# Performance work log

Measured on AMD Instinct MI355X. Metric: run time of the kernel, lower is better.

The kernel has to match this reference:

```python
"""Interleaved hybrid decoder trunk: 4 pre-RMSNorm residual layers cycling three causal token mixers.

Layer i uses token mixer (i mod 3) and is followed by a SwiGLU FFN:
  0: short gated convolution (LFM2-style)  y = W_out(B * conv3(C * h)), with [B|C|h] = x W_in
  1: Griffin recurrent block: GeLU gate branch * RG-LRU(conv4(x W_x)), associative scan over positions
  2: multi-head latent attention (DeepSeek-V3 style) with QK-norm and a shared decoupled rotary key
  3: short gated convolution (own parameters)
Inputs:  x (BATCH, SEQ, D_MODEL) float32, positions (BATCH, SEQ) int32, plus parameters
         stacked per mixer type (leading dim = number of layers using that mixer) or per layer.
Output:  residual stream (BATCH, SEQ, D_MODEL).
"""
import math
import jax, jax.numpy as jnp
from jax import lax

D_MODEL = 1024
BATCH = 8
SEQ = 4096
DEPTH = 4

N_MIXERS = 3
N_CONV_LAYERS = (DEPTH + 2) // 3
N_LRU_LAYERS = (DEPTH + 1) // 3
N_MLA_LAYERS = DEPTH // 3

CONV_WIDTH = 3

LRU_WIDTH = 1280
LRU_BLOCKS = 10
LRU_BLOCK_W = LRU_WIDTH // LRU_BLOCKS
LRU_CONV_WIDTH = 4
LRU_C = 8.0

MLA_HEADS = 8
Q_LORA_RANK = 384
KV_LORA_RANK = 256
QK_NOPE_DIM = 128
QK_ROPE_DIM = 64
V_HEAD_DIM = 128
ROPE_THETA = 10000.0
Q_BLOCK = 128

D_FF = ((8 * D_MODEL // 3 + 255) // 256) * 256

NORM_EPS = 1e-6


def rms_norm(x, g):
    xf = x.astype(jnp.float32)
    y = xf * lax.rsqrt(jnp.mean(xf * xf, axis=-1, keepdims=True) + NORM_EPS)
    return (y * g.astype(jnp.float32)).astype(x.dtype)


def causal_depthwise_conv(x, w):
    width, ch = w.shape
    return lax.conv_general_dilated(
        x, w[:, None, :].astype(x.dtype), window_strides=(1,),
        padding=[(width - 1, 0)], dimension_numbers=('NWC', 'WIO', 'NWC'),
        feature_group_count=ch)


def short_conv_mixer(xn, w_in, w_conv, w_out):
    b_gate, c_gate, h = jnp.split(xn @ w_in, 3, axis=-1)
    y = b_gate * causal_depthwise_conv(c_gate * h, w_conv)
    return y @ w_out


def rg_lru(xs, wa, ba, wx, bx, lam):
    bsz, seq, width = xs.shape
    xb = xs.reshape(bsz, seq, LRU_BLOCKS, LRU_BLOCK_W)
    r = jax.nn.sigmoid(jnp.einsum('bsnd,nde->bsne', xb, wa) + ba).reshape(bsz, seq, width)
    i = jax.nn.sigmoid(jnp.einsum('bsnd,nde->bsne', xb, wx) + bx).reshape(bsz, seq, width)
    log_a = LRU_C * r.astype(jnp.float32) * jax.nn.log_sigmoid(lam.astype(jnp.float32))
    a = jnp.exp(log_a)
    mult = jnp.sqrt(-jnp.expm1(2.0 * log_a))
    b = mult * (i * xs).astype(jnp.float32)

    def combine(left, right):
        a_l, b_l = left
        a_r, b_r = right
        return a_l * a_r, a_r * b_l + b_r

    _, h = lax.associative_scan(combine, (a, b), axis=1)
    return h.astype(xs.dtype)


def recurrent_mixer(xn, w_in, conv_w, conv_b, gate_a_w, gate_a_b, gate_x_w, gate_x_b, lam, w_out):
    gate_branch, rec_branch = jnp.split(xn @ w_in, 2, axis=-1)
    gate = jax.nn.gelu(gate_branch, approximate=True)
    rec = causal_depthwise_conv(rec_branch, conv_w) + conv_b
    h = rg_lru(rec, gate_a_w, gate_a_b, gate_x_w, gate_x_b, lam)
    return (gate * h) @ w_out


def apply_rope(t, cos, sin):
    half = t.shape[-1] // 2
    tf = t.astype(jnp.float32)
    t1, t2 = tf[..., :half], tf[..., half:]
    return jnp.concatenate([t1 * cos - t2 * sin, t2 * cos + t1 * sin], axis=-1).astype(t.dtype)


def mla_mixer(xn, cos, sin, w_down, q_norm, kv_norm, w_uq, w_ukv,
              qn_norm, qr_norm, kn_norm, kr_norm, w_o):
    bsz, seq, _ = xn.shape
    c = xn @ w_down
    c_q = c[..., :Q_LORA_RANK]
    c_kv = c[..., Q_LORA_RANK:Q_LORA_RANK + KV_LORA_RANK]
    k_rope = c[..., Q_LORA_RANK + KV_LORA_RANK:]

    q = (rms_norm(c_q, q_norm) @ w_uq).reshape(bsz, seq, MLA_HEADS, QK_NOPE_DIM + QK_ROPE_DIM)
    kv = (rms_norm(c_kv, kv_norm) @ w_ukv).reshape(bsz, seq, MLA_HEADS, QK_NOPE_DIM + V_HEAD_DIM)
    q_nope = rms_norm(q[..., :QK_NOPE_DIM], qn_norm)
    q_rope = apply_rope(rms_norm(q[..., QK_NOPE_DIM:], qr_norm), cos[:, :, None, :], sin[:, :, None, :])
    k_nope = rms_norm(kv[..., :QK_NOPE_DIM], kn_norm)
    v = kv[..., QK_NOPE_DIM:]
    k_rope = apply_rope(rms_norm(k_rope, kr_norm), cos, sin)

    scale = 1.0 / math.sqrt(QK_NOPE_DIM + QK_ROPE_DIM)
    n_blk = seq // Q_BLOCK

    def to_blocks(t):
        return t.reshape(bsz, n_blk, Q_BLOCK, *t.shape[2:]).transpose(1, 0, 2, 3, 4)

    k_idx = jnp.arange(seq)

    def attend(args):
        qn_b, qr_b, start = args
        s = (jnp.einsum('bqhd,bkhd->bhqk', qn_b, k_nope)
             + jnp.einsum('bqhr,bkr->bhqk', qr_b, k_rope)).astype(jnp.float32) * scale
        q_idx = start + jnp.arange(Q_BLOCK)
        mask = k_idx[None, :] <= q_idx[:, None]
        s = jnp.where(mask, s, jnp.finfo(jnp.float32).min)
        p = jax.nn.softmax(s, axis=-1).astype(v.dtype)
        return jnp.einsum('bhqk,bkhd->bqhd', p, v)

    starts = jnp.arange(n_blk, dtype=jnp.int32) * Q_BLOCK
    o = lax.map(attend, (to_blocks(q_nope), to_blocks(q_rope), starts))
    o = o.transpose(1, 0, 2, 3, 4).reshape(bsz, seq, MLA_HEADS * V_HEAD_DIM)
    return o @ w_o


def swiglu_ffn(xn, w_gu, w_down):
    gate, up = jnp.split(xn @ w_gu, 2, axis=-1)
    return (jax.nn.silu(gate) * up) @ w_down


def setup_inputs(seed: int = 0) -> dict:
    key = jax.random.key(seed)
    ks = iter(jax.random.split(key, 40))
    f32 = jnp.float32
    res = (2 * DEPTH) ** -0.5

    def nrm(shape, scale):
        return jax.random.normal(next(ks), shape, f32) * scale

    def gain(shape):
        return 1.0 + 0.05 * jax.random.normal(next(ks), shape, f32)

    x = jax.random.normal(next(ks), (BATCH, SEQ, D_MODEL), f32)
    offset = jax.random.randint(next(ks), (BATCH, 1), 0, 1024, dtype=jnp.int32)
    positions = offset + jnp.arange(SEQ, dtype=jnp.int32)[None, :]

    mix_norm = gain((DEPTH, D_MODEL))

    nA = N_CONV_LAYERS
    conv_w_in = nrm((nA, D_MODEL, 3 * D_MODEL), D_MODEL ** -0.5)
    conv_w = nrm((nA, CONV_WIDTH, D_MODEL), CONV_WIDTH ** -0.5)
    conv_w_out = nrm((nA, D_MODEL, D_MODEL), D_MODEL ** -0.5 * res)

    nB = N_LRU_LAYERS
    lru_w_in = nrm((nB, D_MODEL, 2 * LRU_WIDTH), D_MODEL ** -0.5)
    lru_conv_w = nrm((nB, LRU_CONV_WIDTH, LRU_WIDTH), LRU_CONV_WIDTH ** -0.5)
    lru_conv_b = nrm((nB, LRU_WIDTH), 0.01)
    lru_gate_a_w = nrm((nB, LRU_BLOCKS, LRU_BLOCK_W, LRU_BLOCK_W), LRU_BLOCK_W ** -0.5)
    lru_gate_a_b = nrm((nB, LRU_BLOCKS, LRU_BLOCK_W), 0.01)
    lru_gate_x_w = nrm((nB, LRU_BLOCKS, LRU_BLOCK_W, LRU_BLOCK_W), LRU_BLOCK_W ** -0.5)
    lru_gate_x_b = nrm((nB, LRU_BLOCKS, LRU_BLOCK_W), 0.01)
    a0 = jax.random.uniform(next(ks), (nB, LRU_WIDTH), f32, 0.9, 0.999)
    lru_lambda = jnp.log(a0) - jnp.log1p(-a0)
    lru_w_out = nrm((nB, LRU_WIDTH, D_MODEL), LRU_WIDTH ** -0.5 * res)

    nC = N_MLA_LAYERS
    mla_w_down = nrm((nC, D_MODEL, Q_LORA_RANK + KV_LORA_RANK + QK_ROPE_DIM), D_MODEL ** -0.5)
    mla_q_norm = gain((nC, Q_LORA_RANK))
    mla_kv_norm = gain((nC, KV_LORA_RANK))
    mla_w_uq = nrm((nC, Q_LORA_RANK, MLA_HEADS * (QK_NOPE_DIM + QK_ROPE_DIM)), Q_LORA_RANK ** -0.5)
    mla_w_ukv = nrm((nC, KV_LORA_RANK, MLA_HEADS * (QK_NOPE_DIM + V_HEAD_DIM)), KV_LORA_RANK ** -0.5)
    mla_qn_norm = gain((nC, QK_NOPE_DIM))
    mla_qr_norm = gain((nC, QK_ROPE_DIM))
    mla_kn_norm = gain((nC, QK_NOPE_DIM))
    mla_kr_norm = gain((nC, QK_ROPE_DIM))
    mla_w_o = nrm((nC, MLA_HEADS * V_HEAD_DIM, D_MODEL), (MLA_HEADS * V_HEAD_DIM) ** -0.5 * res)

    ffn_norm = gain((DEPTH, D_MODEL))
    ffn_w_gu = nrm((DEPTH, D_MODEL, 2 * D_FF), D_MODEL ** -0.5)
    ffn_w_down = nrm((DEPTH, D_FF, D_MODEL), D_FF ** -0.5 * res)

    return {'x': x, 'positions': positions, 'mix_norm': mix_norm,
            'conv_w_in': conv_w_in, 'conv_w': conv_w, 'conv_w_out': conv_w_out,
            'lru_w_in': lru_w_in, 'lru_conv_w': lru_conv_w, 'lru_conv_b': lru_conv_b,
            'lru_gate_a_w': lru_gate_a_w, 'lru_gate_a_b': lru_gate_a_b,
            'lru_gate_x_w': lru_gate_x_w, 'lru_gate_x_b': lru_gate_x_b,
            'lru_lambda': lru_lambda, 'lru_w_out': lru_w_out,
            'mla_w_down': mla_w_down, 'mla_q_norm': mla_q_norm, 'mla_kv_norm': mla_kv_norm,
            'mla_w_uq': mla_w_uq, 'mla_w_ukv': mla_w_ukv,
            'mla_qn_norm': mla_qn_norm, 'mla_qr_norm': mla_qr_norm,
            'mla_kn_norm': mla_kn_norm, 'mla_kr_norm': mla_kr_norm, 'mla_w_o': mla_w_o,
            'ffn_norm': ffn_norm, 'ffn_w_gu': ffn_w_gu, 'ffn_w_down': ffn_w_down}


def reference(x, positions, mix_norm, conv_w_in, conv_w, conv_w_out,
              lru_w_in, lru_conv_w, lru_conv_b, lru_gate_a_w, lru_gate_a_b,
              lru_gate_x_w, lru_gate_x_b, lru_lambda, lru_w_out,
              mla_w_down, mla_q_norm, mla_kv_norm, mla_w_uq, mla_w_ukv,
              mla_qn_norm, mla_qr_norm, mla_kn_norm, mla_kr_norm, mla_w_o,
              ffn_norm, ffn_w_gu, ffn_w_down):
    inv_freq = ROPE_THETA ** (-jnp.arange(0, QK_ROPE_DIM, 2, dtype=jnp.float32) / QK_ROPE_DIM)
    angle = positions.astype(jnp.float32)[..., None] * inv_freq
    cos, sin = jnp.cos(angle), jnp.sin(angle)

    h = x
    for i in range(DEPTH):
        kind, j = i % N_MIXERS, i // N_MIXERS
        xn = rms_norm(h, mix_norm[i])
        if kind == 0:
            y = short_conv_mixer(xn, conv_w_in[j], conv_w[j], conv_w_out[j])
        elif kind == 1:
            y = recurrent_mixer(xn, lru_w_in[j], lru_conv_w[j], lru_conv_b[j],
                                lru_gate_a_w[j], lru_gate_a_b[j], lru_gate_x_w[j],
                                lru_gate_x_b[j], lru_lambda[j], lru_w_out[j])
        else:
            y = mla_mixer(xn, cos, sin, mla_w_down[j], mla_q_norm[j], mla_kv_norm[j],
                          mla_w_uq[j], mla_w_ukv[j], mla_qn_norm[j], mla_qr_norm[j],
                          mla_kn_norm[j], mla_kr_norm[j], mla_w_o[j])
        h = h + y
        h = h + swiglu_ffn(rms_norm(h, ffn_norm[i]), ffn_w_gu[i], ffn_w_down[i])
    return h
```

## Files before the change

### kernel.hip

```cpp
#include <hip/hip_runtime.h>
#include <hip/hip_cooperative_groups.h>
#include <cstdio>
namespace cg = cooperative_groups;

#define LAS __attribute__((address_space(3)))
typedef unsigned short bf16_t;
typedef short bf16x8 __attribute__((ext_vector_type(8)));
typedef short s16x4 __attribute__((ext_vector_type(4)));
typedef float f32x2 __attribute__((ext_vector_type(2)));
typedef float f32x4 __attribute__((ext_vector_type(4)));
typedef float f32x16 __attribute__((ext_vector_type(16)));
typedef unsigned u32x2 __attribute__((ext_vector_type(2)));
typedef unsigned u32x4 __attribute__((ext_vector_type(4)));
typedef __bf16 bf2_t __attribute__((ext_vector_type(2)));

#define PROBE_OP (-1)
#define PROBE_SYNCS 0
#define PROBE_P0 0
constexpr int T = 32768, DM = 1024, SEQ = 4096, NBATCH = 8, DFF = 2816, LW = 1280;
constexpr int NTHREADS = 512;
constexpr float EPS = 1e-6f;
constexpr size_t MiB = 1ull << 20;
constexpr size_t OFF_WCIN = 0;
constexpr size_t OFF_WCOUT = 12 * MiB;
constexpr size_t OFF_WLIN = 16 * MiB;
constexpr size_t OFF_WLG = 21 * MiB;
constexpr size_t OFF_WLOUT = 22 * MiB + MiB / 4;
constexpr size_t OFF_WMD = 24 * MiB + 3 * MiB / 4;
constexpr size_t OFF_WUQ = 26 * MiB + MiB / 4;
constexpr size_t OFF_WUKV = 27 * MiB + 3 * MiB / 8;
constexpr size_t OFF_WO = 28 * MiB + 3 * MiB / 8;
constexpr size_t OFF_WGU = 31 * MiB;
constexpr size_t OFF_WDN = 75 * MiB;
constexpr size_t OFF_HB = 97 * MiB;
constexpr size_t OFF_SSQ = 161 * MiB;
constexpr size_t OFF_CL = OFF_SSQ + 11ull * T * 4;
constexpr size_t OFF_BAR = OFF_CL + 8192;
constexpr size_t OFF_R = 163 * MiB;
constexpr size_t OFF_ACT = OFF_R;
constexpr size_t OFF_U = OFF_R, OFF_BG = OFF_R + 64 * MiB, OFF_Y = OFF_R + 128 * MiB;
constexpr size_t OFF_GATE = OFF_R, OFF_RECB = OFF_R + 80 * MiB, OFF_XS = OFF_R + 160 * MiB, OFF_LA = OFF_R + 240 * MiB, OFF_CARRY = OFF_R + 320 * MiB;
constexpr size_t OFF_CBUF = OFF_R, OFF_OBUF = OFF_R, OFF_QB = OFF_R + 64 * MiB, OFF_KVB = OFF_R + 160 * MiB, OFF_KR = OFF_R + 288 * MiB;
constexpr size_t WS_NEED = OFF_R + 326 * MiB;

struct Params { const void* in[28]; float* out; unsigned char* ws; };
typedef const void* kptr_t;
typedef const __attribute__((address_space(4))) kptr_t* KA;
#define P_IN(i) (ka[(i)])
#define P_OUT ((float*)ka[28])
// ... 115 lines not shown
    PG8_WAIT_V(0);
    if (wr == 0) PG8_BAR;
    PG8_BAR;
#undef PG8_SA
#undef PG8_SB
#undef PG8_STAGE
#undef PG8_LDA
#undef PG8_LDB
#undef PG8_MMA
#undef PG8_WAIT_V
#undef PG8_WAIT_L
#undef PG8_BAR
#undef PG8_SCHED
}
}

struct EP {
    bf16_t* o0; bf16_t* o1; const void* q2; void* q3; void* q4; const void* q5;
    int ld0, ld1, split, mode, type; float inv_dim;
};
#define EP_RS(p) ((const float*)(p).q2)
#define EP_SSQ0(p) ((float*)(p).q3)
#define EP_SSQ1(p) ((float*)(p).q4)
#define EP_RESID(p) ((const float*)(p).q2)
#define EP_FOUT(p) ((float*)(p).q4)
#define EP_XS(p) ((const bf16_t*)(p).q2)
#define EP_BA(p) ((const float*)(p).q3)
#define EP_BX(p) ((const float*)(p).q4)
#define EP_CL(p) ((const float*)(p).q5)
__device__ __forceinline__ void load_rstd(const EP& p, int row0, float (&rstd)[2][4]) {
#pragma unroll
    for (int ai = 0; ai < 2; ++ai)
#pragma unroll
        for (int m = 0; m < 4; ++m) rstd[ai][m] = rsqrtf(EP_RS(p)[row0 + ai * 128 + m * 16] * p.inv_dim + EPS);
}
__device__ __forceinline__ u32x4 pack8(const f32x4 a, const f32x4 b) { u32x4 w; w.x = pk_bf16(a[0], a[1]); w.y = pk_bf16(a[2], a[3]); w.z = pk_bf16(b[0], b[1]); w.w = pk_bf16(b[2], b[3]); return w; }

struct EpiAll {
    static constexpr bool PERM = true;
    EP p;
    __device__ __forceinline__ void operator()(const f32x4 (&acc)[2][2][4][2], const pg8::Unit& u, int wr, int wc, int fr, int fq) const {
        const int row0 = u.pm * 256 + wr * 64 + fr;
        if (p.type == 0) {
            float rstd[2][4]; load_rstd(p, row0, rstd);
            if (u.pn < p.split) {
                const int col = u.pn * 128 + wc * 32 + fq * 8;
#pragma unroll
                for (int ai = 0; ai < 2; ++ai)
#pragma unroll
                    for (int m = 0; m < 4; ++m) {
                        const float r = rstd[ai][m];
                        f32x4 v[2];
#pragma unroll
                        for (int n = 0; n < 2; ++n) {
                            const f32x4 g = acc[ai][0][m][n] * r, uu = acc[ai][1][m][n] * r;
                            if (p.mode == 0) {
#pragma unroll
                                for (int j = 0; j < 4; ++j) v[n][j] = g[j] * fast_sigmoid(g[j]) * uu[j];
                            } else v[n] = g * uu;
                        }
                        *(u32x4*)(p.o0 + (size_t)(row0 + ai * 128 + m * 16) * p.ld0 + col) = pack8(v[0], v[1]);
                    }
            } else {
                const int col = (u.pn - p.split) * 256 + wc * 32 + fq * 8;
#pragma unroll
                for (int ai = 0; ai < 2; ++ai)
#pragma unroll
// ... 9 lines not shown
            const bool second = u.pn >= p.split;
            bf16_t* ob = second ? p.o1 : p.o0; const int ld = second ? p.ld1 : p.ld0;
            const int col = (second ? u.pn - p.split : u.pn) * 256 + wc * 32 + fq * 8;
            const bool gelu = (p.mode == 1) && !second;
#pragma unroll
            for (int ai = 0; ai < 2; ++ai)
#pragma unroll
                for (int m = 0; m < 4; ++m) {
                    const float r = rstd[ai][m]; const int row = row0 + ai * 128 + m * 16;
                    float sq[2];
#pragma unroll
                    for (int bj = 0; bj < 2; ++bj) {
                        f32x4 v0 = acc[ai][bj][m][0] * r, v1 = acc[ai][bj][m][1] * r;
                        if (gelu) {
#pragma unroll
                            for (int j = 0; j < 4; ++j) {
                                const float a = v0[j], b = v1[j];
                                v0[j] = a * fast_sigmoid(1.5957691216f * (a + 0.044715f * a * a * a));
                                v1[j] = b * fast_sigmoid(1.5957691216f * (b + 0.044715f * b * b * b));
                            }
                        }
                        sq[bj] = (v0[0] * v0[0] + v0[1] * v0[1]) + (v0[2] * v0[2] + v0[3] * v0[3]) + (v1[0] * v1[0] + v1[1] * v1[1]) + (v1[2] * v1[2] + v1[3] * v1[3]);
                        *(u32x4*)(ob + (size_t)row * ld + col + bj * 128) = pack8(v0, v1);
                    }
                    if (p.mode == 2) {
                        float s = (u.pn == 2) ? sq[0] : sq[0] + sq[1];
                        s += __shfl_xor(s, 16); s += __shfl_xor(s, 32);
                        if (fq == 0) atomicAdd((u.pn == 0 ? EP_SSQ0(p) : EP_SSQ1(p)) + row, s);
                    }
                }
        } else if (p.type == 2) {
            const int col0 = u.pn * 256 + wc * 32 + 8 * fq;
#pragma unroll
            for (int ai = 0; ai < 2; ++ai)
#pragma unroll
                for (int m = 0; m < 4; ++m) {
                    const int row = row0 + ai * 128 + m * 16; const size_t off = (size_t)row * DM + col0;
                    float s = 0.f;
#pragma unroll
                    for (int bj = 0; bj < 2; ++bj) {
                        const f32x4 b0 = *(const f32x4*)(EP_RESID(p) + off + bj * 128), b1 = *(const f32x4*)(EP_RESID(p) + off + bj * 128 + 4);
                        const f32x4 o0 = b0 + acc[ai][bj][m][0], o1 = b1 + acc[ai][bj][m][1];
                        *(f32x4*)(EP_FOUT(p) + off + bj * 128) = o0; *(f32x4*)(EP_FOUT(p) + off + bj * 128 + 4) = o1;
                        *(u32x4*)(p.o0 + off + bj * 128) = pack8(o0, o1);
                        s += (o0[0] * o0[0] + o0[1] * o0[1]) + (o0[2] * o0[2] + o0[3] * o0[3]) + (o1[0] * o1[0] + o1[1] * o1[1]) + (o1[2] * o1[2] + o1[3] * o1[3]);
                    }
                    s += __shfl_xor(s, 16); s += __shfl_xor(s, 32);
                    if (fq == 0) atomicAdd(EP_SSQ0(p) + row, s);
                    asm volatile("" ::: "memory");
                }
        } else {
            const int col = u.pn * 128 + wc * 32 + fq * 8;
#pragma unroll
            for (int n = 0; n < 2; ++n) {
                const f32x4 ba = *(const f32x4*)(EP_BA(p) + col + 4 * n), bx = *(const f32x4*)(EP_BX(p) + col + 4 * n), cl = *(const f32x4*)(EP_CL(p) + col + 4 * n);
#pragma unroll
                for (int ai = 0; ai < 2; ++ai)
#pragma unroll
                    for (int m = 0; m < 4; ++m) {
                        const size_t off = (size_t)(row0 + ai * 128 + m * 16) * LW + col + 4 * n;
                        const u32x2 xw = *(const u32x2*)(EP_XS(p) + off);
                        const float xv[4] = {bf_lo(xw.x), bf_hi(xw.x), bf_lo(xw.y), bf_hi(xw.y)};
                        f32x4 la, bb;
#pragma unroll
                        for (int j = 0; j < 4; ++j) {
                            const float r = fast_sigmoid(acc[ai][0][m][n][j] + ba[j]), ig = fast_sigmoid(acc[ai][1][m][n][j] + bx[j]);
                            const float l = r * cl[j];
                            const float a2 = __builtin_amdgcn_exp2f(2.0f * l);
                            la[j] = l; bb[j] = sqrtf(fmaxf(1.0f - a2, 0.f)) * ig * xv[j];
                        }
                        u32x2 w0, w1; w0.x = pk_bf16(la[0], la[1]); w0.y = pk_bf16(la[2], la[3]); w1.x = pk_bf16(bb[0], bb[1]); w1.y = pk_bf16(bb[2], bb[3]);
                        *(u32x2*)(p.o0 + off) = w0;
                        *(u32x2*)(p.o1 + off) = w1;
                    }
            }
        }
    }
};

struct Job { const float* src; int K, ldsrc; bf16_t* dst; int ndst; const float* gain; int perm; };
__device__ __forceinline__ int src_col(int perm, int n0, int nsrc) {
    const int tile = n0 >> 8, r = n0 & 255;
    if (perm == 1) return r < 128 ? 128 * tile + r : DFF + 128 * tile + (r - 128);
    if (perm == 2) return tile < 8 ? (r < 128 ? 1024 + 128 * tile + r : 2048 + 128 * tile + (r - 128)) : (tile - 8) * 256 + r;
    if (perm == 3) return n0 < 256 ? 384 + n0 : (n0 < 640 ? n0 - 256 : (n0 == 640 ? 640 : -1));
    return n0 < nsrc ? n0 : -1;
}
__device__ __forceinline__ void get_job(KA ka, int j, Job& jb) {
    unsigned char* const ws = P_WS;
    const float* mixn = (const float*)P_IN(2); const float* ffnn = (const float*)P_IN(25);
        if (j < 2) { jb = Job{(const float*)P_IN(3) + (size_t)j * DM * 3072, DM, 3072, (bf16_t*)(ws + OFF_WCIN) + (size_t)j * 3072 * DM, 3072, mixn + (j == 0 ? 0 : 3) * DM, 2}; }
    else if (j < 4) { const int i = j - 2; jb = Job{(const float*)P_IN(5) + (size_t)i * DM * DM, DM, DM, (bf16_t*)(ws + OFF_WCOUT) + (size_t)i * DM * DM, DM, nullptr, 0}; }
    else if (j == 4) jb = Job{(const float*)P_IN(6), DM, 2 * LW, (bf16_t*)(ws + OFF_WLIN), 2 * LW, mixn + 1 * DM, 0};
    else if (j == 5) jb = Job{(const float*)P_IN(14), LW, DM, (bf16_t*)(ws + OFF_WLOUT), DM, nullptr, 0};
    else if (j == 6) jb = Job{(const float*)P_IN(15), DM, 704, (bf16_t*)(ws + OFF_WMD), 768, mixn + 2 * DM, 3};
    else if (j == 7) jb = Job{(const float*)P_IN(18), 384, 1536, (bf16_t*)(ws + OFF_WUQ), 1536, (const float*)P_IN(16), 0};
    else if (j == 8) jb = Job{(const float*)P_IN(19), 256, 2048, (bf16_t*)(ws + OFF_WUKV), 2048, (const float*)P_IN(17), 0};
    else if (j == 9) jb = Job{(const float*)P_IN(24), DM, DM, (bf16_t*)(ws + OFF_WO), DM, nullptr, 0};
    else if (j < 14) { const int i = j - 10; jb = Job{(const float*)P_IN(26) + (size_t)i * DM * 2 * DFF, DM, 2 * DFF, (bf16_t*)(ws + OFF_WGU) + (size_t)i * 2 * DFF * DM, 2 * DFF, ffnn + i * DM, 1}; }
    else { const int i = j - 14; jb = Job{(const float*)P_IN(27) + (size_t)i * DFF * DM, DFF, DM, (bf16_t*)(ws + OFF_WDN) + (size_t)i * DM * DFF, DM, nullptr, 0}; }
}
__device__ void phase0(KA ka, LAS unsigned char* lds) {
    unsigned char* const ws = P_WS;
    const int tid = otid(), G = ogrid(), bx = obid(), lane = tid & 63, wid = tid >> 6;
    { float* z = (float*)(ws + OFF_SSQ) + T; const int n = 10 * T; for (int i = bx * NTHREADS + tid; i < n; i += G * NTHREADS) z[i] = 0.f; }
    if (bx == 0) { unsigned* bw = (unsigned*)(ws + OFF_BAR); for (int i = tid; i < 3456; i += NTHREADS) bw[i] = 0u; }
    if (bx == 0) { const float* lam = (const float*)P_IN(13); float* cl = (float*)(ws + OFF_CL); for (int c = tid; c < LW; c += NTHREADS) cl[c] = -8.0f * 1.4426950408889634f * log1pf(expf(-lam[c])); }
// ... 56 lines not shown
        }
    }
}
__device__ void conv4_phase(KA ka) {
    unsigned char* const ws = P_WS;
    const bf16_t* R = (const bf16_t*)(ws + OFF_RECB); bf16_t* XS = (bf16_t*)(ws + OFF_XS);
    const float* cw = (const float*)P_IN(7); const float* cb = (const float*)P_IN(8);
    const int nitem = (T / 16) * 160;
    const int gstride = ogrid() * NTHREADS;
    for (int id = obid() * NTHREADS + otid(); id < nitem; id += gstride) {
        const int cgp = id % 160, rc = id / 160, c0 = cgp * 8, t0 = rc * 16;
        float w0[8], w1[8], w2[8], w3[8], bs[8], x3[8], x2[8], x1[8];
#pragma unroll
        for (int j = 0; j < 8; ++j) { w0[j] = cw[c0 + j]; w1[j] = cw[LW + c0 + j]; w2[j] = cw[2 * LW + c0 + j]; w3[j] = cw[3 * LW + c0 + j]; bs[j] = cb[c0 + j]; x3[j] = 0.f; x2[j] = 0.f; x1[j] = 0.f; }
        if ((t0 & (SEQ - 1)) != 0) {
            const u32x4 a = *(const u32x4*)(R + (size_t)(t0 - 3) * LW + c0), b = *(const u32x4*)(R + (size_t)(t0 - 2) * LW + c0), c = *(const u32x4*)(R + (size_t)(t0 - 1) * LW + c0);
            x3[0] = bf_lo(a.x); x3[1] = bf_hi(a.x); x3[2] = bf_lo(a.y); x3[3] = bf_hi(a.y); x3[4] = bf_lo(a.z); x3[5] = bf_hi(a.z); x3[6] = bf_lo(a.w); x3[7] = bf_hi(a.w);
            x2[0] = bf_lo(b.x); x2[1] = bf_hi(b.x); x2[2] = bf_lo(b.y); x2[3] = bf_hi(b.y); x2[4] = bf_lo(b.z); x2[5] = bf_hi(b.z); x2[6] = bf_lo(b.w); x2[7] = bf_hi(b.w);
            x1[0] = bf_lo(c.x); x1[1] = bf_hi(c.x); x1[2] = bf_lo(c.y); x1[3] = bf_hi(c.y); x1[4] = bf_lo(c.z); x1[5] = bf_hi(c.z); x1[6] = bf_lo(c.w); x1[7] = bf_hi(c.w);
        }
#pragma unroll 4
        for (int r = 0; r < 16; ++r) {
            const size_t off = (size_t)(t0 + r) * LW + c0;
            const u32x4 a = *(const u32x4*)(R + off);
            const float xc[8] = {bf_lo(a.x), bf_hi(a.x), bf_lo(a.y), bf_hi(a.y), bf_lo(a.z), bf_hi(a.z), bf_lo(a.w), bf_hi(a.w)};
            float y[8];
#pragma unroll
            for (int j = 0; j < 8; ++j) { y[j] = bs[j] + w0[j] * x3[j] + w1[j] * x2[j] + w2[j] * x1[j] + w3[j] * xc[j]; x3[j] = x2[j]; x2[j] = x1[j]; x1[j] = xc[j]; }
            u32x4 w; w.x = pk_bf16(y[0], y[1]); w.y = pk_bf16(y[2], y[3]); w.z = pk_bf16(y[4], y[5]); w.w = pk_bf16(y[6], y[7]);
            *(u32x4*)(XS + off) = w;
        }
    }
}
__device__ void scan1_phase(KA ka) {
    unsigned char* const ws = P_WS;
    const unsigned* LA = (const unsigned*)(ws + OFF_LA); const unsigned* BB = (const unsigned*)(ws + OFF_RECB);
    f32x2* CA = (f32x2*)(ws + OFF_CARRY); f32x2* CH = CA + NBATCH * 64 * 640;
    const int nitem = NBATCH * 64 * 640;
    const int gstride = ogrid() * NTHREADS;
    for (int id = obid() * NTHREADS + otid(); id < nitem; id += gstride) {
        const int cp = id % 640, bj = id / 640;
        const size_t base = (size_t)bj * 64 * 640 + cp;
        float s0 = 0.f, s1 = 0.f, h0 = 0.f, h1 = 0.f;
#pragma unroll 8
        for (int t = 0; t < 64; ++t) {
            const unsigned l = LA[base + (size_t)t * 640], b = BB[base + (size_t)t * 640];
            const float l0 = bf_lo(l), l1 = bf_hi(l);
            s0 += l0; s1 += l1;
            h0 = __builtin_amdgcn_exp2f(l0) * h0 + bf_lo(b); h1 = __builtin_amdgcn_exp2f(l1) * h1 + bf_hi(b);
        }
        CA[id] = (f32x2){s0, s1}; CH[id] = (f32x2){h0, h1};
    }
}
__device__ void scan2_phase(KA ka) {
    unsigned char* const ws = P_WS;
    const unsigned* LA = (const unsigned*)(ws + OFF_LA); const unsigned* BB = (const unsigned*)(ws + OFF_RECB); unsigned* GT = (unsigned*)(ws + OFF_GATE);
    const f32x2* CA = (const f32x2*)(ws + OFF_CARRY); const f32x2* CH = CA + NBATCH * 64 * 640;
    const int nitem = NBATCH * 64 * 640;
    const int gstride = ogrid() * NTHREADS;
    for (int id = obid() * NTHREADS + otid(); id < nitem; id += gstride) {
        const int cp = id % 640, bj = id / 640, j = bj & 63, b0 = bj - j;
        float h0 = 0.f, h1 = 0.f;
        for (int jj = 0; jj < j; ++jj) { const f32x2 a = CA[(size_t)(b0 + jj) * 640 + cp], hh = CH[(size_t)(b0 + jj) * 640 + cp];
            h0 = __builtin_amdgcn_exp2f(a.x) * h0 + hh.x; h1 = __builtin_amdgcn_exp2f(a.y) * h1 + hh.y; }
        const size_t base = (size_t)bj * 64 * 640 + cp;
#pragma unroll 8
        for (int t = 0; t < 64; ++t) {
            const size_t o = base + (size_t)t * 640;
            const unsigned l = LA[o], b = BB[o], g = GT[o];
            h0 = __builtin_amdgcn_exp2f(bf_lo(l)) * h0 + bf_lo(b); h1 = __builtin_amdgcn_exp2f(bf_hi(l)) * h1 + bf_hi(b);
            GT[o] = pk_bf16(bf_lo(g) * h0, bf_hi(g) * h1);
        }
    }
}
__device__ void prep_phase(KA ka) {
    unsigned char* const ws = P_WS;
    const int tid = otid(), lane = tid & 63, wid = tid >> 6, G = ogrid(), bx = obid();
    bf16_t* QB = (bf16_t*)(ws + OFF_QB); bf16_t* KVB = (bf16_t*)(ws + OFF_KVB); bf16_t* KR = (bf16_t*)(ws + OFF_KR); const bf16_t* CB = (const bf16_t*)(ws + OFF_CBUF);
    const int* pos = (const int*)P_IN(1);
    const float* qn = (const float*)P_IN(20); const float* qr = (const float*)P_IN(21); const float* kn = (const float*)P_IN(22); const float* kr = (const float*)P_IN(23);
    const float QS = 0.07216878364870322f * 1.4426950408889634f;
    const float qn0 = qn[2 * lane], qn1 = qn[2 * lane + 1], kn0 = kn[2 * lane], kn1 = kn[2 * lane + 1], qrg = qr[lane], krg = kr[lane];
    const float inv_freq = exp2f(-(float)(lane & 31) * (13.287712379549449f / 32.0f));
    for (int t = bx * 8 + wid; t < T; t += G * 8) {
        const float ang = (float)pos[t] * inv_freq;
        const float nrev = rintf(ang * 0.15915494309189535f);
        float rr = fmaf(-nrev, 6.2831854820251465f, ang); rr = fmaf(-nrev, -1.7484556000744883e-07f, rr);
        const float sn = __sinf(rr), cs = __cosf(rr);
        {
            const float x = bf1(CB[(size_t)t * 768 + 640 + lane]);
            const float rstd = rsqrtf(wave_sum(x * x) * (1.0f / 64.0f) + EPS);
            const float xr = x * rstd * krg, pr = __shfl_xor(xr, 32);
            const float o = lane < 32 ? xr * cs - pr * sn : xr * cs + pr * sn;
            KR[(size_t)t * 64 + lane] = (bf16_t)(pk_bf16(o, 0.f) & 0xffffu);
        }
#pragma unroll 2
        for (int h = 0; h < 8; ++h) {
            unsigned* qp = (unsigned*)(QB + (size_t)t * 1536 + h * 192) + lane;
            const unsigned qw = *qp; const float q0 = bf_lo(qw), q1 = bf_hi(qw);
            bf16_t* qrp = QB + (size_t)t * 1536 + h * 192 + 128 + lane; const float xq = bf1(*qrp);
            unsigned* kp = (unsigned*)(KVB + (size_t)t * 2048 + h * 256) + lane;
            const unsigned kw = *kp; const float k0 = bf_lo(kw), k1 = bf_hi(kw);
            const float rq = rsqrtf(wave_sum(q0 * q0 + q1 * q1) * (1.0f / 128.0f) + EPS) * QS;
            const float rk = rsqrtf(wave_sum(k0 * k0 + k1 * k1) * (1.0f / 128.0f) + EPS);
            const float rqr = rsqrtf(wave_sum(xq * xq) * (1.0f / 64.0f) + EPS);
            *qp = pk_bf16(q0 * rq * qn0, q1 * rq * qn1);
            *kp = pk_bf16(k0 * rk * kn0, k1 * rk * kn1);
            const float xr = xq * rqr * qrg, pr = __shfl_xor(xr, 32);
            const float o = (lane < 32 ? xr * cs - pr * sn : xr * cs + pr * sn) * QS;
            *qrp = (bf16_t)(pk_bf16(o, 0.f) & 0xffffu);
        }
    }
}

constexpr int KP = 400, VP = 320, KBUF = 64 * KP, VBUF = 64 * VP;
__device__ __forceinline__ int crow(int r, int hi) { return (r & 3) + 8 * (r >> 2) + 4 * hi; }
__device__ void attn_phase(KA ka, LAS unsigned char* lds) {
    unsigned char* const ws = P_WS;
    const int tid = otid(), lane = tid & 63, w = __builtin_amdgcn_readfirstlane(tid >> 6), G = ogrid(), bx = obid();
    const bf16_t* QB = (const bf16_t*)(ws + OFF_QB); const bf16_t* KVB = (const bf16_t*)(ws + OFF_KVB); const bf16_t* KR = (const bf16_t*)(ws + OFF_KR); bf16_t* OB = (bf16_t*)(ws + OFF_OBUF);
    const int c = lane & 31, hi = lane >> 5;
    const int kn_key0 = tid >> 4, kn_ch = tid & 15;
    const int kr_key = tid >> 3, kr_ch = tid & 7;
    const unsigned kvoff = (unsigned)(kn_key0 * 4096 + kn_ch * 16), kroff = (unsigned)(kr_key * 128 + kr_ch * 16);
    const unsigned k_rd = (unsigned)(c * KP + hi * 16);
    const int g4 = lane >> 4, i16 = lane & 15, qq = i16 >> 2, pp = i16 & 3;
    const unsigned v_rd = (unsigned)((4 * hi + qq) * VP + (g4 & 1) * 32 + pp * 8);
    const int vcu = (G % 8 == 0) ? (bx % 8) * (G / 8) + bx / 8 : bx;
    for (int vw = vcu; vw < 256; vw += G) {
        const int bh = vw >> 2, sub = vw & 3, b = bh >> 3, h = bh & 7;
        for (int ui = 0; ui < 4; ++ui) {
            const int qb = ui == 0 ? 15 - sub : (ui == 1 ? 8 + sub : (ui == 2 ? 7 - sub : sub));
            const int q0 = qb * 256 + w * 32;
            const char* qbase = (const char*)(QB + ((size_t)b * SEQ + q0) * 1536 + h * 192);
            asm volatile("" : "+s"(qbase));
            const unsigned qoff = (unsigned)(c * 3072 + hi * 16);
            bf16x8 qf[12];
#pragma unroll
            for (int ks = 0; ks < 12; ++ks) qf[ks] = *(const bf16x8*)(qbase + qoff + ks * 32);
            f32x16 oacc[4];
#pragma unroll
            for (int i = 0; i < 4; ++i)
#pragma unroll
                for (int j = 0; j < 16; ++j) oacc[i][j] = 0.f;
// ... 223 lines not shown
        case OP_DOWN:
            gt = GT_RESID; g = pg8::Gemm{(const bf16_t*)(ws + OFF_ACT), (const bf16_t*)(ws + OFF_WDN) + (size_t)L * DM * DFF, T, DM, DFF, DFF, 0};
            e.q2 = P_OUT; e.q4 = P_OUT; e.o0 = hb; e.q3 = ssq + (size_t)(L < 3 ? 2 * L + 2 : 10) * T; break;
        case OP_LIN:
            gt = GT_STORE; g = pg8::Gemm{hb, (const bf16_t*)(ws + OFF_WLIN), T, 2 * LW, DM, DM, 0};
            e.o0 = (bf16_t*)(ws + OFF_GATE); e.ld0 = LW; e.o1 = (bf16_t*)(ws + OFF_RECB); e.ld1 = LW; e.split = 5; e.mode = 1; e.q2 = ssq + (size_t)(2 * L) * T; e.inv_dim = 1.0f / DM; break;
        case OP_CONV4: conv4_phase(ka); break;
        case OP_GATE:
            gt = GT_GATE; g = pg8::Gemm{(const bf16_t*)(ws + OFF_XS), (const bf16_t*)(ws + OFF_WLG), T, 2 * LW, 256, LW, 256};
            e.o0 = (bf16_t*)(ws + OFF_LA); e.o1 = (bf16_t*)(ws + OFF_RECB); e.q2 = (const bf16_t*)(ws + OFF_XS);
            e.q3 = (void*)P_IN(10); e.q4 = (void*)P_IN(12); e.q5 = (const float*)(ws + OFF_CL); break;
        case OP_SCAN1: scan1_phase(ka); break;
        case OP_SCAN2: scan2_phase(ka); break;
        case OP_LOUT:
            gt = GT_RESID; g = pg8::Gemm{(const bf16_t*)(ws + OFF_GATE), (const bf16_t*)(ws + OFF_WLOUT), T, DM, LW, LW, 0};
            e.q2 = resid_in; e.q4 = P_OUT; e.o0 = hb; e.q3 = ssq + (size_t)(2 * L + 1) * T; break;
        case OP_MDOWN:
            gt = GT_STORE; g = pg8::Gemm{hb, (const bf16_t*)(ws + OFF_WMD), T, 768, DM, DM, 0};
            e.o0 = (bf16_t*)(ws + OFF_CBUF); e.ld0 = 768; e.split = 1 << 20; e.mode = 2; e.q2 = ssq + (size_t)(2 * L) * T; e.inv_dim = 1.0f / DM;
            e.q3 = ssq + (size_t)8 * T; e.q4 = ssq + (size_t)9 * T; break;
        case OP_UQ:
            gt = GT_STORE; g = pg8::Gemm{(const bf16_t*)(ws + OFF_CBUF) + 256, (const bf16_t*)(ws + OFF_WUQ), T, 1536, 384, 768, 0};
            e.o0 = (bf16_t*)(ws + OFF_QB); e.ld0 = 1536; e.split = 1 << 20; e.mode = 0; e.q2 = ssq + (size_t)9 * T; e.inv_dim = 1.0f / 384.0f; break;
        case OP_UKV:
            gt = GT_STORE; g = pg8::Gemm{(const bf16_t*)(ws + OFF_CBUF), (const bf16_t*)(ws + OFF_WUKV), T, 2048, 256, 768, 0};
            e.o0 = (bf16_t*)(ws + OFF_KVB); e.ld0 = 2048; e.split = 1 << 20; e.mode = 0; e.q2 = ssq + (size_t)8 * T; e.inv_dim = 1.0f / 256.0f; break;
        case OP_PREP: prep_phase(ka); break;
        case OP_ATTN: attn_phase(ka, lds); break;
        case OP_WO:
            gt = GT_RESID; g = pg8::Gemm{(const bf16_t*)(ws + OFF_OBUF), (const bf16_t*)(ws + OFF_WO), T, DM, DM, DM, 0};
            e.q2 = resid_in; e.q4 = P_OUT; e.o0 = hb; e.q3 = ssq + (size_t)(2 * L + 1) * T; break;
        default: break;
        }
        if (gt != GT_NONE) {
            pg8::StaticOrder S; S.init(g.M, g.N, ogrid(), obid());
            e.type = gt - 1;
            EpiAll E{e}; pg8::gemm_phase<EpiAll>(lds, g, S, E);
        }
        if (sync_after) GRID_BAR();
        if (PROBE_OP >= 0 && op == PROBE_OP && rep == 0) { if (!sync_after) GRID_BAR(); rep = 1; --st; } else rep = 0;
    }
}

constexpr int LDS_BYTES = pg8::STAGE_BYTES + 64;

extern "C" void kernel_launch(void* const* d_in, const int* in_sizes, int n_in, void* d_out, int out_size, void* d_ws, size_t ws_size, hipStream_t stream) {
    static int grid_blocks = 0;
    if (grid_blocks == 0) {
        if (n_in != 28 || ws_size < WS_NEED) { fprintf(stderr, "kernel_launch: unexpected inputs (n_in %d, ws %zu, need %zu)\n", n_in, ws_size, (size_t)WS_NEED); grid_blocks = -1; return; }
        int dev = 0, cus = 0, per_cu = 0;
        hipGetDevice(&dev);
        hipDeviceGetAttribute(&cus, hipDeviceAttributeMultiprocessorCount, dev);
        hipFuncSetAttribute((const void*)mega_fwd, hipFuncAttributeMaxDynamicSharedMemorySize, LDS_BYTES);
        hipOccupancyMaxActiveBlocksPerMultiprocessor(&per_cu, (const void*)mega_fwd, NTHREADS, LDS_BYTES);
        if (per_cu < 1) { fprintf(stderr, "kernel_launch: occupancy query returned %d\n", per_cu); per_cu = 1; }
        grid_blocks = cus;
        (void)hipGetLastError();
    }
    if (grid_blocks < 0) return;
    Params p{};
    for (int i = 0; i < 28; ++i) p.in[i] = d_in[i];
    p.out = (float*)d_out; p.ws = (unsigned char*)d_ws;
    void* args[] = {&p};
    hipError_t e = hipLaunchCooperativeKernel((const void*)mega_fwd, dim3(grid_blocks), dim3(NTHREADS), args, LDS_BYTES, stream);
    if (e != hipSuccess) fprintf(stderr, "cooperative launch failed: %s (grid %d)\n", hipGetErrorString(e), grid_blocks);
}
```

Measured before the change: 4.880 ms.

## Vectorize scan and MLA prep phases, prefetch epilogue residual loads

The two RG-LRU scan phases now have each thread handle 8 channels with 16-byte bf16 loads and float carries, where before each handled 2 channels with 4-byte loads. The MLA prep phase is restructured so each lane processes 16 q/k elements per head with vectorized loads and 8-lane shuffle reductions, all heads handled in parallel. GEMM epilogues batch their residual and xs loads ahead of compute, and rsqrt/sqrt are replaced with raw hardware intrinsics. The probe mechanism is generalized to a bitmask, disabled by default. The goal is fewer, wider memory transactions. The cost is higher register pressure and slightly looser math precision.

```diff
diff --git a/kernel.hip b/kernel.hip
--- a/kernel.hip
+++ b/kernel.hip
@@ -14,7 +14,7 @@
 typedef unsigned u32x4 __attribute__((ext_vector_type(4)));
 typedef __bf16 bf2_t __attribute__((ext_vector_type(2)));
 
-#define PROBE_OP (-1)
+#define PROBE_MASK 0x0u
 #define PROBE_SYNCS 0
 #define PROBE_P0 0
 constexpr int T = 32768, DM = 1024, SEQ = 4096, NBATCH = 8, DFF = 2816, LW = 1280;
@@ -196,7 +196,7 @@
 #pragma unroll
     for (int ai = 0; ai < 2; ++ai)
 #pragma unroll
-        for (int m = 0; m < 4; ++m) rstd[ai][m] = rsqrtf(EP_RS(p)[row0 + ai * 128 + m * 16] * p.inv_dim + EPS);
+        for (int m = 0; m < 4; ++m) rstd[ai][m] = __builtin_amdgcn_rsqf(EP_RS(p)[row0 + ai * 128 + m * 16] * p.inv_dim + EPS);
 }
 __device__ __forceinline__ u32x4 pack8(const f32x4 a, const f32x4 b) { u32x4 w; w.x = pk_bf16(a[0], a[1]); w.y = pk_bf16(a[2], a[3]); w.z = pk_bf16(b[0], b[1]); w.w = pk_bf16(b[2], b[3]); return w; }
 
@@ -272,47 +272,62 @@
         } else if (p.type == 2) {
             const int col0 = u.pn * 256 + wc * 32 + 8 * fq;
 #pragma unroll
-            for (int ai = 0; ai < 2; ++ai)
+            for (int ai = 0; ai < 2; ++ai) {
+                f32x4 rb[4][2][2];
+#pragma unroll
+                for (int m = 0; m < 4; ++m)
+#pragma unroll
+                    for (int bj = 0; bj < 2; ++bj) {
+                        const float* rp = EP_RESID(p) + (size_t)(row0 + ai * 128 + m * 16) * DM + col0 + bj * 128;
+                        rb[m][bj][0] = *(const f32x4*)rp; rb[m][bj][1] = *(const f32x4*)(rp + 4);
+                    }
+                asm volatile("" ::: "memory");
 #pragma unroll
                 for (int m = 0; m < 4; ++m) {
                     const int row = row0 + ai * 128 + m * 16; const size_t off = (size_t)row * DM + col0;
                     float s = 0.f;
 #pragma unroll
                     for (int bj = 0; bj < 2; ++bj) {
-                        const f32x4 b0 = *(const f32x4*)(EP_RESID(p) + off + bj * 128), b1 = *(const f32x4*)(EP_RESID(p) + off + bj * 128 + 4);
-                        const f32x4 o0 = b0 + acc[ai][bj][m][0], o1 = b1 + acc[ai][bj][m][1];
+                        const f32x4 o0 = rb[m][bj][0] + acc[ai][bj][m][0], o1 = rb[m][bj][1] + acc[ai][bj][m][1];
                         *(f32x4*)(EP_FOUT(p) + off + bj * 128) = o0; *(f32x4*)(EP_FOUT(p) + off + bj * 128 + 4) = o1;
                         *(u32x4*)(p.o0 + off + bj * 128) = pack8(o0, o1);
                         s += (o0[0] * o0[0] + o0[1] * o0[1]) + (o0[2] * o0[2] + o0[3] * o0[3]) + (o1[0] * o1[0] + o1[1] * o1[1]) + (o1[2] * o1[2] + o1[3] * o1[3]);
                     }
                     s += __shfl_xor(s, 16); s += __shfl_xor(s, 32);
                     if (fq == 0) atomicAdd(EP_SSQ0(p) + row, s);
-                    asm volatile("" ::: "memory");
                 }
+                asm volatile("" ::: "memory");
+            }
         } else {
             const int col = u.pn * 128 + wc * 32 + fq * 8;
 #pragma unroll
             for (int n = 0; n < 2; ++n) {
                 const f32x4 ba = *(const f32x4*)(EP_BA(p) + col + 4 * n), bx = *(const f32x4*)(EP_BX(p) + col + 4 * n), cl = *(const f32x4*)(EP_CL(p) + col + 4 * n);
+                u32x2 xw[2][4];
+#pragma unroll
+                for (int ai = 0; ai < 2; ++ai)
+#pragma unroll
+                    for (int m = 0; m < 4; ++m) xw[ai][m] = *(const u32x2*)(EP_XS(p) + (size_t)(row0 + ai * 128 + m * 16) * LW + col + 4 * n);
+                asm volatile("" ::: "memory");
 #pragma unroll
                 for (int ai = 0; ai < 2; ++ai)
 #pragma unroll
                     for (int m = 0; m < 4; ++m) {
                         const size_t off = (size_t)(row0 + ai * 128 + m * 16) * LW + col + 4 * n;
-                        const u32x2 xw = *(const u32x2*)(EP_XS(p) + off);
-                        const float xv[4] = {bf_lo(xw.x), bf_hi(xw.x), bf_lo(xw.y), bf_hi(xw.y)};
+                        const float xv[4] = {bf_lo(xw[ai][m].x), bf_hi(xw[ai][m].x), bf_lo(xw[ai][m].y), bf_hi(xw[ai][m].y)};
                         f32x4 la, bb;
 #pragma unroll
                         for (int j = 0; j < 4; ++j) {
                             const float r = fast_sigmoid(acc[ai][0][m][n][j] + ba[j]), ig = fast_sigmoid(acc[ai][1][m][n][j] + bx[j]);
                             const float l = r * cl[j];
                             const float a2 = __builtin_amdgcn_exp2f(2.0f * l);
-                            la[j] = l; bb[j] = sqrtf(fmaxf(1.0f - a2, 0.f)) * ig * xv[j];
+                            la[j] = l; bb[j] = __builtin_amdgcn_sqrtf(fmaxf(1.0f - a2, 0.f)) * ig * xv[j];
                         }
                         u32x2 w0, w1; w0.x = pk_bf16(la[0], la[1]); w0.y = pk_bf16(la[2], la[3]); w1.x = pk_bf16(bb[0], bb[1]); w1.y = pk_bf16(bb[2], bb[3]);
                         *(u32x2*)(p.o0 + off) = w0;
                         *(u32x2*)(p.o1 + off) = w1;
                     }
+                asm volatile("" ::: "memory");
             }
         }
     }
@@ -435,47 +450,62 @@
         }
     }
 }
+__device__ __forceinline__ void unpack8(const u32x4 w, float (&v)[8]) { v[0] = bf_lo(w.x); v[1] = bf_hi(w.x); v[2] = bf_lo(w.y); v[3] = bf_hi(w.y); v[4] = bf_lo(w.z); v[5] = bf_hi(w.z); v[6] = bf_lo(w.w); v[7] = bf_hi(w.w); }
 __device__ void scan1_phase(KA ka) {
     unsigned char* const ws = P_WS;
-    const unsigned* LA = (const unsigned*)(ws + OFF_LA); const unsigned* BB = (const unsigned*)(ws + OFF_RECB);
-    f32x2* CA = (f32x2*)(ws + OFF_CARRY); f32x2* CH = CA + NBATCH * 64 * 640;
-    const int nitem = NBATCH * 64 * 640;
+    const bf16_t* LA = (const bf16_t*)(ws + OFF_LA); const bf16_t* BB = (const bf16_t*)(ws + OFF_RECB);
+    float* CA = (float*)(ws + OFF_CARRY); float* CH = CA + NBATCH * 64 * LW;
+    const int nitem = NBATCH * 64 * 160;
     const int gstride = ogrid() * NTHREADS;
     for (int id = obid() * NTHREADS + otid(); id < nitem; id += gstride) {
-        const int cp = id % 640, bj = id / 640;
-        const size_t base = (size_t)bj * 64 * 640 + cp;
-        float s0 = 0.f, s1 = 0.f, h0 = 0.f, h1 = 0.f;
+        const int c8 = id % 160, bj = id / 160;
+        const size_t base = (size_t)bj * 64 * LW + c8 * 8;
+        float s[8], h[8];
+#pragma unroll
+        for (int k = 0; k < 8; ++k) { s[k] = 0.f; h[k] = 0.f; }
 #pragma unroll 8
         for (int t = 0; t < 64; ++t) {
-            const unsigned l = LA[base + (size_t)t * 640], b = BB[base + (size_t)t * 640];
-            const float l0 = bf_lo(l), l1 = bf_hi(l);
-            s0 += l0; s1 += l1;
-            h0 = __builtin_amdgcn_exp2f(l0) * h0 + bf_lo(b); h1 = __builtin_amdgcn_exp2f(l1) * h1 + bf_hi(b);
-        }
-        CA[id] = (f32x2){s0, s1}; CH[id] = (f32x2){h0, h1};
+            float l[8], b[8]; unpack8(*(const u32x4*)(LA + base + (size_t)t * LW), l); unpack8(*(const u32x4*)(BB + base + (size_t)t * LW), b);
+#pragma unroll
+            for (int k = 0; k < 8; ++k) { s[k] += l[k]; h[k] = __builtin_amdgcn_exp2f(l[k]) * h[k] + b[k]; }
+        }
+        float* ca = CA + (size_t)bj * LW + c8 * 8; float* ch = CH + (size_t)bj * LW + c8 * 8;
+        *(f32x4*)ca = (f32x4){s[0], s[1], s[2], s[3]}; *(f32x4*)(ca + 4) = (f32x4){s[4], s[5], s[6], s[7]};
+        *(f32x4*)ch = (f32x4){h[0], h[1], h[2], h[3]}; *(f32x4*)(ch + 4) = (f32x4){h[4], h[5], h[6], h[7]};
     }
 }
 __device__ void scan2_phase(KA ka) {
     unsigned char* const ws = P_WS;
-    const unsigned* LA = (const unsigned*)(ws + OFF_LA); const unsigned* BB = (const unsigned*)(ws + OFF_RECB); unsigned* GT = (unsigned*)(ws + OFF_GATE);
-    const f32x2* CA = (const f32x2*)(ws + OFF_CARRY); const f32x2* CH = CA + NBATCH * 64 * 640;
-    const int nitem = NBATCH * 64 * 640;
+    const bf16_t* LA = (const bf16_t*)(ws + OFF_LA); const bf16_t* BB = (const bf16_t*)(ws + OFF_RECB); bf16_t* GT = (bf16_t*)(ws + OFF_GATE);
+    const float* CA = (const float*)(ws + OFF_CARRY); const float* CH = CA + NBATCH * 64 * LW;
+    const int nitem = NBATCH * 64 * 160;
     const int gstride = ogrid() * NTHREADS;
     for (int id = obid() * NTHREADS + otid(); id < nitem; id += gstride) {
-        const int cp = id % 640, bj = id / 640, j = bj & 63, b0 = bj - j;
-        float h0 = 0.f, h1 = 0.f;
-        for (int jj = 0; jj < j; ++jj) { const f32x2 a = CA[(size_t)(b0 + jj) * 640 + cp], hh = CH[(size_t)(b0 + jj) * 640 + cp];
-            h0 = __builtin_amdgcn_exp2f(a.x) * h0 + hh.x; h1 = __builtin_amdgcn_exp2f(a.y) * h1 + hh.y; }
-        const size_t base = (size_t)bj * 64 * 640 + cp;
+        const int c8 = id % 160, bj = id / 160, j = bj & 63, b0 = bj - j;
+        float h[8];
+#pragma unroll
+        for (int k = 0; k < 8; ++k) h[k] = 0.f;
+        const float* ca = CA + (size_t)b0 * LW + c8 * 8; const float* ch = CH + (size_t)b0 * LW + c8 * 8;
+#pragma unroll 8
+        for (int jj = 0; jj < j; ++jj) {
+            const f32x4 a0 = *(const f32x4*)(ca + (size_t)jj * LW), a1 = *(const f32x4*)(ca + (size_t)jj * LW + 4);
+            const f32x4 h0 = *(const f32x4*)(ch + (size_t)jj * LW), h1 = *(const f32x4*)(ch + (size_t)jj * LW + 4);
+#pragma unroll
+            for (int k = 0; k < 4; ++k) { h[k] = __builtin_amdgcn_exp2f(a0[k]) * h[k] + h0[k]; h[4 + k] = __builtin_amdgcn_exp2f(a1[k]) * h[4 + k] + h1[k]; }
+        }
+        const size_t base = (size_t)bj * 64 * LW + c8 * 8;
 #pragma unroll 8
         for (int t = 0; t < 64; ++t) {
-            const size_t o = base + (size_t)t * 640;
-            const unsigned l = LA[o], b = BB[o], g = GT[o];
-            h0 = __builtin_amdgcn_exp2f(bf_lo(l)) * h0 + bf_lo(b); h1 = __builtin_amdgcn_exp2f(bf_hi(l)) * h1 + bf_hi(b);
-            GT[o] = pk_bf16(bf_lo(g) * h0, bf_hi(g) * h1);
-        }
-    }
-}
+            const size_t o = base + (size_t)t * LW;
+            float l[8], b[8], g[8]; unpack8(*(const u32x4*)(LA + o), l); unpack8(*(const u32x4*)(BB + o), b); unpack8(*(const u32x4*)(GT + o), g);
+#pragma unroll
+            for (int k = 0; k < 8; ++k) { h[k] = __builtin_amdgcn_exp2f(l[k]) * h[k] + b[k]; g[k] *= h[k]; }
+            u32x4 w; w.x = pk_bf16(g[0], g[1]); w.y = pk_bf16(g[2], g[3]); w.z = pk_bf16(g[4], g[5]); w.w = pk_bf16(g[6], g[7]);
+            *(u32x4*)(GT + o) = w;
+        }
+    }
+}
+__device__ __forceinline__ float sum8(float v) { v += __shfl_xor(v, 1); v += __shfl_xor(v, 2); v += __shfl_xor(v, 4); return v; }
 __device__ void prep_phase(KA ka) {
     unsigned char* const ws = P_WS;
     const int tid = otid(), lane = tid & 63, wid = tid >> 6, G = ogrid(), bx = obid();
@@ -483,36 +513,52 @@
     const int* pos = (const int*)P_IN(1);
     const float* qn = (const float*)P_IN(20); const float* qr = (const float*)P_IN(21); const float* kn = (const float*)P_IN(22); const float* kr = (const float*)P_IN(23);
     const float QS = 0.07216878364870322f * 1.4426950408889634f;
-    const float qn0 = qn[2 * lane], qn1 = qn[2 * lane + 1], kn0 = kn[2 * lane], kn1 = kn[2 * lane + 1], qrg = qr[lane], krg = kr[lane];
-    const float inv_freq = exp2f(-(float)(lane & 31) * (13.287712379549449f / 32.0f));
+    const int h = lane >> 3, j = lane & 7;
+    float qng[16], kng[16], qrg[8], krg[8], ifq[8];
+#pragma unroll
+    for (int e = 0; e < 16; ++e) { qng[e] = qn[16 * j + e] * QS; kng[e] = kn[16 * j + e]; }
+#pragma unroll
+    for (int e = 0; e < 8; ++e) { qrg[e] = qr[8 * j + e] * QS; krg[e] = kr[8 * j + e]; ifq[e] = exp2f(-(float)(8 * (j & 3) + e) * (13.287712379549449f / 32.0f)); }
     for (int t = bx * 8 + wid; t < T; t += G * 8) {
-        const float ang = (float)pos[t] * inv_freq;
-        const float nrev = rintf(ang * 0.15915494309189535f);
-        float rr = fmaf(-nrev, 6.2831854820251465f, ang); rr = fmaf(-nrev, -1.7484556000744883e-07f, rr);
-        const float sn = __sinf(rr), cs = __cosf(rr);
-        {
-            const float x = bf1(CB[(size_t)t * 768 + 640 + lane]);
-            const float rstd = rsqrtf(wave_sum(x * x) * (1.0f / 64.0f) + EPS);
-            const float xr = x * rstd * krg, pr = __shfl_xor(xr, 32);
-            const float o = lane < 32 ? xr * cs - pr * sn : xr * cs + pr * sn;
-            KR[(size_t)t * 64 + lane] = (bf16_t)(pk_bf16(o, 0.f) & 0xffffu);
-        }
-#pragma unroll 2
-        for (int h = 0; h < 8; ++h) {
-            unsigned* qp = (unsigned*)(QB + (size_t)t * 1536 + h * 192) + lane;
-            const unsigned qw = *qp; const float q0 = bf_lo(qw), q1 = bf_hi(qw);
-            bf16_t* qrp = QB + (size_t)t * 1536 + h * 192 + 128 + lane; const float xq = bf1(*qrp);
-            unsigned* kp = (unsigned*)(KVB + (size_t)t * 2048 + h * 256) + lane;
-            const unsigned kw = *kp; const float k0 = bf_lo(kw), k1 = bf_hi(kw);
-            const float rq = rsqrtf(wave_sum(q0 * q0 + q1 * q1) * (1.0f / 128.0f) + EPS) * QS;
-            const float rk = rsqrtf(wave_sum(k0 * k0 + k1 * k1) * (1.0f / 128.0f) + EPS);
-            const float rqr = rsqrtf(wave_sum(xq * xq) * (1.0f / 64.0f) + EPS);
-            *qp = pk_bf16(q0 * rq * qn0, q1 * rq * qn1);
-            *kp = pk_bf16(k0 * rk * kn0, k1 * rk * kn1);
-            const float xr = xq * rqr * qrg, pr = __shfl_xor(xr, 32);
-            const float o = (lane < 32 ? xr * cs - pr * sn : xr * cs + pr * sn) * QS;
-            *qrp = (bf16_t)(pk_bf16(o, 0.f) & 0xffffu);
-        }
+        bf16_t* qp = QB + (size_t)t * 1536 + h * 192; bf16_t* kp = KVB + (size_t)t * 2048 + h * 256;
+        const u32x4 qa = *(const u32x4*)(qp + 16 * j), qb2 = *(const u32x4*)(qp + 16 * j + 8), qc = *(const u32x4*)(qp + 128 + 8 * j);
+        const u32x4 kA = *(const u32x4*)(kp + 16 * j), kB = *(const u32x4*)(kp + 16 * j + 8);
+        const u32x4 kc = *(const u32x4*)(CB + (size_t)t * 768 + 640 + 8 * j);
+        const float fp = (float)pos[t];
+        float cs[8], sn[8];
+#pragma unroll
+        for (int e = 0; e < 8; ++e) {
+            const float ang = fp * ifq[e];
+            const float nrev = rintf(ang * 0.15915494309189535f);
+            float rr = fmaf(-nrev, 6.2831854820251465f, ang); rr = fmaf(-nrev, -1.7484556000744883e-07f, rr);
+            sn[e] = __sinf(rr); cs[e] = __cosf(rr);
+        }
+        float q[16], k[16], xq[8], xk[8];
+        unpack8(qa, *(float(*)[8])&q[0]); unpack8(qb2, *(float(*)[8])&q[8]); unpack8(kA, *(float(*)[8])&k[0]); unpack8(kB, *(float(*)[8])&k[8]); unpack8(qc, xq); unpack8(kc, xk);
+        float sq = 0.f, sk = 0.f, sqr = 0.f, skr = 0.f;
+#pragma unroll
+        for (int e = 0; e < 16; ++e) { sq += q[e] * q[e]; sk += k[e] * k[e]; }
+#pragma unroll
+        for (int e = 0; e < 8; ++e) { sqr += xq[e] * xq[e]; skr += xk[e] * xk[e]; }
+        sq = sum8(sq); sk = sum8(sk); sqr = sum8(sqr); skr = sum8(skr);
+        const float rq = rsqrtf(sq * (1.0f / 128.0f) + EPS), rk = rsqrtf(sk * (1.0f / 128.0f) + EPS), rqr = rsqrtf(sqr * (1.0f / 64.0f) + EPS), rkr = rsqrtf(skr * (1.0f / 64.0f) + EPS);
+#pragma unroll
+        for (int e = 0; e < 16; ++e) { q[e] *= rq * qng[e]; k[e] *= rk * kng[e]; }
+        float oq[8], ok[8];
+#pragma unroll
+        for (int e = 0; e < 8; ++e) {
+            const float a = xq[e] * rqr * qrg[e], pa = __shfl_xor(a, 4);
+            const float b = xk[e] * rkr * krg[e], pb = __shfl_xor(b, 4);
+            oq[e] = j < 4 ? a * cs[e] - pa * sn[e] : a * cs[e] + pa * sn[e];
+            ok[e] = j < 4 ? b * cs[e] - pb * sn[e] : b * cs[e] + pb * sn[e];
+        }
+        u32x4 w;
+        w.x = pk_bf16(q[0], q[1]); w.y = pk_bf16(q[2], q[3]); w.z = pk_bf16(q[4], q[5]); w.w = pk_bf16(q[6], q[7]); *(u32x4*)(qp + 16 * j) = w;
+        w.x = pk_bf16(q[8], q[9]); w.y = pk_bf16(q[10], q[11]); w.z = pk_bf16(q[12], q[13]); w.w = pk_bf16(q[14], q[15]); *(u32x4*)(qp + 16 * j + 8) = w;
+        w.x = pk_bf16(oq[0], oq[1]); w.y = pk_bf16(oq[2], oq[3]); w.z = pk_bf16(oq[4], oq[5]); w.w = pk_bf16(oq[6], oq[7]); *(u32x4*)(qp + 128 + 8 * j) = w;
+        w.x = pk_bf16(k[0], k[1]); w.y = pk_bf16(k[2], k[3]); w.z = pk_bf16(k[4], k[5]); w.w = pk_bf16(k[6], k[7]); *(u32x4*)(kp + 16 * j) = w;
+        w.x = pk_bf16(k[8], k[9]); w.y = pk_bf16(k[10], k[11]); w.z = pk_bf16(k[12], k[13]); w.w = pk_bf16(k[14], k[15]); *(u32x4*)(kp + 16 * j + 8) = w;
+        if (h == 0) { w.x = pk_bf16(ok[0], ok[1]); w.y = pk_bf16(ok[2], ok[3]); w.z = pk_bf16(ok[4], ok[5]); w.w = pk_bf16(ok[6], ok[7]); *(u32x4*)(KR + (size_t)t * 64 + 8 * j) = w; }
     }
 }
 
@@ -802,13 +848,15 @@
             e.q2 = resid_in; e.q4 = P_OUT; e.o0 = hb; e.q3 = ssq + (size_t)(2 * L + 1) * T; break;
         default: break;
         }
+        if (gt == GT_RESID && ((PROBE_MASK >> op) & 1u) && rep == 0) {
+            e.q4 = ws + OFF_R + 192 * MiB; e.o0 = (bf16_t*)(ws + OFF_R + 256 * MiB); e.q3 = ssq + (size_t)10 * T; }
         if (gt != GT_NONE) {
             pg8::StaticOrder S; S.init(g.M, g.N, ogrid(), obid());
             e.type = gt - 1;
             EpiAll E{e}; pg8::gemm_phase<EpiAll>(lds, g, S, E);
         }
         if (sync_after) GRID_BAR();
-        if (PROBE_OP >= 0 && op == PROBE_OP && rep == 0) { if (!sync_after) GRID_BAR(); rep = 1; --st; } else rep = 0;
+        if (((PROBE_MASK >> op) & 1u) && rep == 0) { if (!sync_after) GRID_BAR(); rep = 1; --st; } else rep = 0;
     }
 }
 
```

After: 4.584 ms. 6.1% less time.
